# Performance work log

Measured on AMD Instinct MI355X. Metric: run time of the kernel, lower is better.

Reference implementation:

```python
"""Hybrid parallel-branch decoder layer (Griffin-style gated merge of three token mixers).

Inputs:
  x         (BATCH, SEQ, D_MODEL)  residual stream
  mem       (BATCH, MEM_LEN, D_MODEL) fixed memory tokens
  positions (BATCH, SEQ) int32 absolute positions used by rotary embeddings
  per-layer parameters stacked along a leading DEPTH axis
Output:
  (BATCH, SEQ, D_MODEL)

Per layer: h = RMSNorm(x); one combined input projection of h is partitioned into
  branch A: DSA sparse attention (lightweight ReLU indexer -> top-k key gather) + SiLU gate path
  branch B: multi-head latent attention (low-rank q / kv, decoupled rotary key) + SiLU gate path
  branch M: 4-head cross-attention into the memory tokens + SiLU gate path
  three per-channel sigmoid merge gates (one per branch)
Each branch output * silu(gate path) is projected to D_MODEL, the branches are merged by
their sigmoid gates, and one output projection returns to the residual stream.
"""
import jax, jax.numpy as jnp
from jax import lax
import numpy as np

D_MODEL = 1024
BATCH = 8
SEQ = 2048
DEPTH = 1

MEM_LEN = 256
ROPE_THETA = 500000.0
EPS = 1e-6
NEG = -1e30
Q_BLOCK = 128
N_BRANCH = 3
BRANCH_WIDTH = 512
A_HEADS = 8
A_HEAD_DIM = 64
A_ROT = A_HEAD_DIM // 4
IDX_HEADS = 8
IDX_DIM = 64
TOPK_MAX = 256
B_HEADS = 8
B_NOPE = 64
B_ROPE = 32
B_VDIM = 64
B_QK = B_NOPE + B_ROPE
B_Q_RANK = 384
B_KV_RANK = 256
M_HEADS = 4
M_HEAD_DIM = 128

SPLITS = (
    A_HEADS * A_HEAD_DIM,
    A_HEADS * A_HEAD_DIM,
    A_HEADS * A_HEAD_DIM,
    IDX_HEADS * IDX_DIM,
    IDX_DIM,
    IDX_HEADS,
    BRANCH_WIDTH,
    B_Q_RANK,
    B_KV_RANK,
    B_ROPE,
    BRANCH_WIDTH,
    M_HEADS * M_HEAD_DIM,
    BRANCH_WIDTH,
    N_BRANCH * D_MODEL,
)
D_IN = (4 * A_HEADS * A_HEAD_DIM + IDX_DIM + IDX_HEADS + BRANCH_WIDTH
        + B_Q_RANK + B_KV_RANK + B_ROPE + BRANCH_WIDTH
        + M_HEADS * M_HEAD_DIM + BRANCH_WIDTH + N_BRANCH * D_MODEL)


def rms_norm(x, g):
    xf = x.astype(jnp.float32)
    y = xf * lax.rsqrt(jnp.mean(xf * xf, axis=-1, keepdims=True) + EPS)
    return (y * g.astype(jnp.float32)).astype(x.dtype)


def rope_tables(positions, rot_dim):
    inv_freq = ROPE_THETA ** (-(jnp.arange(0, rot_dim, 2, dtype=jnp.float32) / rot_dim))
    ang = positions.astype(jnp.float32)[..., None] * inv_freq
    return jnp.cos(ang), jnp.sin(ang)


def rotate(x, cos, sin):
    half = x.shape[-1] // 2
    x1 = x[..., :half].astype(jnp.float32)
    x2 = x[..., half:].astype(jnp.float32)
    return jnp.concatenate([x1 * cos - x2 * sin, x2 * cos + x1 * sin], axis=-1).astype(x.dtype)


def partial_rope(x, cos, sin):
    rd = 2 * cos.shape[-1]
    return jnp.concatenate([rotate(x[..., :rd], cos, sin), x[..., rd:]], axis=-1)


def to_blocks(t, nb):
    b = t.shape[0]
    return jnp.moveaxis(t.reshape((b, nb, Q_BLOCK) + t.shape[2:]), 1, 0)


def from_blocks(t):
    t = jnp.moveaxis(t, 0, 1)
    return t.reshape((t.shape[0], t.shape[1] * t.shape[2]) + t.shape[3:])


def dsa_attention(q, k, v, qi, ki, wi):
    """q,k,v (B,S,H,D); qi (B,S,HI,DI); ki (B,S,DI); wi (B,S,HI). Causal top-k sparse attention."""
    b, s, h, d = q.shape
    nb = s // Q_BLOCK
    topk = min(TOPK_MAX, s // 4)
    key_pos = jnp.arange(s)
    ki_f = ki.astype(jnp.float32)
    scale = d ** -0.5

    def one_block(args):
        qb, qib, wib, start = args
        q_pos = start + jnp.arange(Q_BLOCK)
        causal = key_pos[None, :] <= q_pos[:, None]
        dots = jnp.einsum('bqhc,bsc->bhqs', qib.astype(jnp.float32), ki_f) * (IDX_DIM ** -0.5)
        index = jnp.einsum('bhqs,bqh->bqs', jax.nn.relu(dots),
                           wib.astype(jnp.float32) * (IDX_HEADS ** -0.5))
        index = jnp.where(causal[None], index, NEG)
        _, idx = lax.top_k(index, topk)
        valid = idx <= q_pos[None, :, None]
        k_sel = jax.vmap(lambda kb, ib: kb[ib])(k, idx)
        v_sel = jax.vmap(lambda vb, ib: vb[ib])(v, idx)
        sc = jnp.einsum('bqhd,bqkhd->bhqk', qb, k_sel).astype(jnp.float32) * scale
        sc = jnp.where(valid[:, None], sc, NEG)
        p = jax.nn.softmax(sc, axis=-1).astype(v.dtype)
        return jnp.einsum('bhqk,bqkhd->bqhd', p, v_sel)

    starts = jnp.arange(nb) * Q_BLOCK
    out = lax.map(one_block, (to_blocks(q, nb), to_blocks(qi, nb), to_blocks(wi, nb), starts))
    return from_blocks(out)


def causal_attention(q, k, v):
    """Dense causal attention swept over 128-query blocks. q,k (B,S,H,Dq); v (B,S,H,Dv)."""
    b, s, h, dq = q.shape
    nb = s // Q_BLOCK
    key_pos = jnp.arange(s)
    scale = dq ** -0.5

    def one_block(args):
        qb, start = args
        q_pos = start + jnp.arange(Q_BLOCK)
        sc = jnp.einsum('bqhd,bkhd->bhqk', qb, k).astype(jnp.float32) * scale
        sc = jnp.where((key_pos[None, :] <= q_pos[:, None])[None, None], sc, NEG)
        p = jax.nn.softmax(sc, axis=-1).astype(v.dtype)
        return jnp.einsum('bhqk,bkhd->bqhd', p, v)

    starts = jnp.arange(nb) * Q_BLOCK
    return from_blocks(lax.map(one_block, (to_blocks(q, nb), starts)))


def setup_inputs(seed: int = 0) -> dict:
    key = jax.random.key(seed)
    ks = jax.random.split(key, 24)
    f32 = jnp.float32

    def w(k, shape, fan_in):
        return jax.random.normal(k, shape, f32) * (fan_in ** -0.5)

    def gain(k, shape):
        return 1.0 + 0.02 * jax.random.normal(k, shape, f32)

    x = jax.random.normal(ks[0], (BATCH, SEQ, D_MODEL), f32)
    mem = jax.random.normal(ks[1], (BATCH, MEM_LEN, D_MODEL), f32)
    offsets = jax.random.randint(ks[2], (BATCH, 1), 0, 4096, dtype=jnp.int32)
    positions = offsets + jnp.arange(SEQ, dtype=jnp.int32)[None, :]
    return {
        "x": x,
        "mem": mem,
        "positions": positions,
        "g_norm": gain(ks[3], (DEPTH, D_MODEL)),
        "w_in": w(ks[4], (DEPTH, D_MODEL, D_IN), D_MODEL),
        "g_qn_a": gain(ks[5], (DEPTH, A_HEAD_DIM)),
        "g_kn_a": gain(ks[6], (DEPTH, A_HEAD_DIM)),
        "g_cq": gain(ks[7], (DEPTH, B_Q_RANK)),
        "g_ckv": gain(ks[8], (DEPTH, B_KV_RANK)),
        "w_uq": w(ks[9], (DEPTH, B_Q_RANK, B_HEADS * B_QK), B_Q_RANK),
        "w_ukv": w(ks[10], (DEPTH, B_KV_RANK, B_HEADS * (B_NOPE + B_VDIM)), B_KV_RANK),
        "g_qn_b": gain(ks[11], (DEPTH, B_QK)),
        "g_kn_b": gain(ks[12], (DEPTH, B_QK)),
        "g_mem": gain(ks[13], (DEPTH, D_MODEL)),
        "w_mem_kv": w(ks[14], (DEPTH, D_MODEL, 2 * M_HEADS * M_HEAD_DIM), D_MODEL),
        "g_qn_m": gain(ks[15], (DEPTH, M_HEAD_DIM)),
        "g_kn_m": gain(ks[16], (DEPTH, M_HEAD_DIM)),
        "w_branch": w(ks[17], (DEPTH, N_BRANCH, BRANCH_WIDTH, D_MODEL), BRANCH_WIDTH),
        "w_out": w(ks[18], (DEPTH, D_MODEL, D_MODEL), D_MODEL),
    }


def reference(x, mem, positions, g_norm, w_in, g_qn_a, g_kn_a, g_cq, g_ckv, w_uq, w_ukv,
              g_qn_b, g_kn_b, g_mem, w_mem_kv, g_qn_m, g_kn_m, w_branch, w_out):
    b, s, _ = x.shape
    m_len = mem.shape[1]
    cos_a, sin_a = rope_tables(positions, A_ROT)
    cos_b, sin_b = rope_tables(positions, B_ROPE)
    split_at = [int(o) for o in np.cumsum(SPLITS)[:-1]]

    for layer in range(DEPTH):
        h = rms_norm(x, g_norm[layer])
        proj = h @ w_in[layer]
        (q_a, k_a, v_a, q_i, k_i, w_i, z_a, c_q, c_kv, k_rope, z_b, q_m, z_m,
         gate_logits) = jnp.split(proj, split_at, axis=-1)

        q_a = partial_rope(rms_norm(q_a.reshape(b, s, A_HEADS, A_HEAD_DIM), g_qn_a[layer]),
                           cos_a[:, :, None], sin_a[:, :, None])
        k_a = partial_rope(rms_norm(k_a.reshape(b, s, A_HEADS, A_HEAD_DIM), g_kn_a[layer]),
                           cos_a[:, :, None], sin_a[:, :, None])
        v_a = v_a.reshape(b, s, A_HEADS, A_HEAD_DIM)
        q_i = partial_rope(q_i.reshape(b, s, IDX_HEADS, IDX_DIM), cos_a[:, :, None], sin_a[:, :, None])
        k_i = partial_rope(k_i, cos_a, sin_a)
        o_a = dsa_attention(q_a, k_a, v_a, q_i, k_i, w_i)

        q_b = (rms_norm(c_q, g_cq[layer]) @ w_uq[layer]).reshape(b, s, B_HEADS, B_QK)
        kv_b = (rms_norm(c_kv, g_ckv[layer]) @ w_ukv[layer]).reshape(b, s, B_HEADS, B_NOPE + B_VDIM)
        k_nope, v_b = kv_b[..., :B_NOPE], kv_b[..., B_NOPE:]
        k_b = jnp.concatenate(
            [k_nope, jnp.broadcast_to(k_rope[:, :, None, :], (b, s, B_HEADS, B_ROPE))], axis=-1)
        q_b = rms_norm(q_b, g_qn_b[layer])
        k_b = rms_norm(k_b, g_kn_b[layer])
        q_b = jnp.concatenate(
            [q_b[..., :B_NOPE], rotate(q_b[..., B_NOPE:], cos_b[:, :, None], sin_b[:, :, None])], axis=-1)
        k_b = jnp.concatenate(
            [k_b[..., :B_NOPE], rotate(k_b[..., B_NOPE:], cos_b[:, :, None], sin_b[:, :, None])], axis=-1)
        o_b = causal_attention(q_b, k_b, v_b)

        kv_m = (rms_norm(mem, g_mem[layer]) @ w_mem_kv[layer]).reshape(b, m_len, 2, M_HEADS, M_HEAD_DIM)
        k_m = rms_norm(kv_m[:, :, 0], g_kn_m[layer])
        v_m = kv_m[:, :, 1]
        q_m = rms_norm(q_m.reshape(b, s, M_HEADS, M_HEAD_DIM), g_qn_m[layer])
        sc_m = jnp.einsum('bqhd,bmhd->bhqm', q_m, k_m).astype(jnp.float32) * (M_HEAD_DIM ** -0.5)
        p_m = jax.nn.softmax(sc_m, axis=-1).astype(v_m.dtype)
        o_m = jnp.einsum('bhqm,bmhd->bqhd', p_m, v_m)

        ys = jnp.stack([
            o_a.reshape(b, s, BRANCH_WIDTH) * jax.nn.silu(z_a),
            o_b.reshape(b, s, BRANCH_WIDTH) * jax.nn.silu(z_b),
            o_m.reshape(b, s, BRANCH_WIDTH) * jax.nn.silu(z_m),
        ], axis=0)
        branch = jnp.einsum('nbsw,nwd->nbsd', ys, w_branch[layer])
        gates = jax.nn.sigmoid(
            gate_logits.reshape(b, s, N_BRANCH, D_MODEL).astype(jnp.float32)).astype(x.dtype)
        merged = jnp.einsum('bsnd,nbsd->bsd', gates, branch)
        x = x + merged @ w_out[layer]
    return x
```

## Files before the change

kernel.hip:

```cpp
#include <hip/hip_runtime.h>
#include <cstdio>
#include <cstdint>
namespace pg8 {
#define PG8_LAS __attribute__((address_space(3)))
typedef unsigned short bf16_t;
typedef short bf16x8 __attribute__((ext_vector_type(8)));
typedef float f32x4 __attribute__((ext_vector_type(4)));
typedef unsigned u32x4 __attribute__((ext_vector_type(4)));
constexpr int BM = 256, BK = 64, HALF = 128, HTB = HALF * BK * 2  , STAGE_BYTES = 8 * HTB, NXCD = 8, WGM = 8;

__host__ __device__ __forceinline__ int lds_byte(int r, int c) { const int st = (r >> 4) * 2 + (c >> 5), rr = r & 15, cc = c & 31, ob = rr * 64 + cc * 2; return st * 1024 + (ob ^ (((ob >> 9) & 1) << 5)); }
__host__ __device__ __forceinline__ void stage_rc(int b, int& R, int& C) { const int st = b / 1024, sb = b % 1024, swz = sb ^ (((sb >> 9) & 1) << 5); R = (st >> 1) * 16 + swz / 64; C = (st & 1) * 32 + (swz % 64) / 2; }
__host__ __device__ __forceinline__ int perm32(int rho) { const int n = rho >> 4, i = rho & 15; return 8 * (i >> 2) + 4 * n + (i & 3); }

struct Unit { int pm, pn; };
struct Gemm { const bf16_t* A; const bf16_t* Bt; int M, N, K, lda; };

struct StaticOrder {
    int nM, nN, nwg, G, c;
    __host__ __device__ void init(int M, int N, int G_, int c_) { nM = M / BM; nN = N / BM; nwg = nM * nN; G = G_; c = c_; }
    __host__ __device__ bool next(int i, Unit& u) const {
        const long L = (long)i * G + c; if (L >= nwg) return false;
        int wgid = (int)L; { const int q = nwg / NXCD, r = nwg % NXCD, xcd = wgid % NXCD, off = wgid / NXCD; wgid = (xcd < r ? xcd * (q + 1) : r * (q + 1) + (xcd - r) * q) + off; }
        const int nig = WGM * nN, gid = wgid / nig, fm = gid * WGM, gsz = (nM - fm) < WGM ? (nM - fm) : WGM;
// ... 263 lines not shown
    v2u* o8 = (v2u*)orow + lane;
#pragma unroll
    for (int j = 0; j < 4; ++j) { const f32x4 gg = gr[64 * j]; v2u w; w.x = pk2(v[j].x * rstd * gg.x, v[j].y * rstd * gg.y); w.y = pk2(v[j].z * rstd * gg.z, v[j].w * rstd * gg.w); o8[64 * j] = w; }
}

#define ROPE8(v, sub, c8, s8) do { _Pragma("unroll") for (int j_ = 0; j_ < 8; ++j_) { const float pv_ = __shfl_xor(v[j_], 1); \
        const float r0_ = v[j_] * c8[j_] - pv_ * s8[j_], r1_ = v[j_] * c8[j_] + pv_ * s8[j_]; v[j_] = (sub) == 0 ? r0_ : ((sub) == 1 ? r1_ : v[j_]); } } while (0)

__device__ __forceinline__ void post1_row(const bf16* Prow, bf16* Orow, const float* ra, const float* gqa, const float* gka, const float* gcq, const float* gckv, const float* gqm, float* WIrow, int lane) {
    const int sub = lane & 7;
    const v4u z4 = (v4u){0u, 0u, 0u, 0u};
    const v4u w_qa = *(const v4u*)(Prow + C_QA + 8 * lane);
    const v4u w_ka = *(const v4u*)(Prow + C_KA + 8 * lane);
    const v4u w_qi = *(const v4u*)(Prow + C_QI + 8 * lane);
    const v4u w_qm = *(const v4u*)(Prow + C_QM + 8 * lane);
    v4u w_ki = z4, w_cq = z4, w_ckv = z4; float w_wi = 0.f;
    if (lane < 8) { w_ki = *(const v4u*)(Prow + C_KI + 8 * lane); w_wi = bf1(Prow[C_WI + lane]); }
    if (lane < 48) w_cq = *(const v4u*)(Prow + C_CQ + 8 * lane);
    if (lane < 32) w_ckv = *(const v4u*)(Prow + C_CKV + 8 * lane);
    float c8[8], s8[8];
#pragma unroll
    for (int j = 0; j < 8; ++j) { c8[j] = ra[j]; s8[j] = ra[8 + j]; }
    float ga[8], gk[8], gm[8], gq[8], gc[8];
#pragma unroll
    for (int j = 0; j < 8; ++j) { ga[j] = gqa[8 * sub + j]; gk[j] = gka[8 * sub + j]; gm[j] = gqm[8 * (lane & 15) + j]; gq[j] = lane < 48 ? gcq[8 * lane + j] : 0.f; gc[j] = lane < 32 ? gckv[8 * lane + j] : 0.f; }
    { float v[8]; UNPACK8(w_qa, v); float ss = 0.f;
#pragma unroll
      for (int j = 0; j < 8; ++j) ss += v[j] * v[j];
      ss += __shfl_xor(ss, 1); ss += __shfl_xor(ss, 2); ss += __shfl_xor(ss, 4);
      const float rstd = 1.0f / sqrtf(ss * (1.f / 64.f) + EPS);
#pragma unroll
      for (int j = 0; j < 8; ++j) v[j] = v[j] * rstd * ga[j];
      ROPE8(v, sub, c8, s8);
#pragma unroll
      for (int j = 0; j < 8; ++j) v[j] *= SCALE_A;
      *(v4u*)(Orow + C_QA + 8 * lane) = PACK8(v); }
    { float v[8]; UNPACK8(w_ka, v); float ss = 0.f;
#pragma unroll
      for (int j = 0; j < 8; ++j) ss += v[j] * v[j];
      ss += __shfl_xor(ss, 1); ss += __shfl_xor(ss, 2); ss += __shfl_xor(ss, 4);
      const float rstd = 1.0f / sqrtf(ss * (1.f / 64.f) + EPS);
#pragma unroll
      for (int j = 0; j < 8; ++j) v[j] = v[j] * rstd * gk[j];
      ROPE8(v, sub, c8, s8);
      *(v4u*)(Orow + C_KA + 8 * lane) = PACK8(v); }
    { float v[8]; UNPACK8(w_qi, v);
      ROPE8(v, sub, c8, s8);
      *(v4u*)(Orow + C_QI + 8 * lane) = PACK8(v); }
    { float v[8]; UNPACK8(w_ki, v);
      ROPE8(v, sub, c8, s8);
      if (lane < 8) *(v4u*)(Orow + C_KI + 8 * lane) = PACK8(v); }
    if (lane < 8) WIrow[lane] = w_wi * SCALE_I;
    { float v[8]; UNPACK8(w_cq, v); float ss = 0.f;
#pragma unroll
      for (int j = 0; j < 8; ++j) ss += v[j] * v[j];
      ss = wave_sum(ss); const float rstd = 1.0f / sqrtf(ss * (1.f / 384.f) + EPS);
      if (lane < 48) {
#pragma unroll
          for (int j = 0; j < 8; ++j) v[j] = v[j] * rstd * gq[j];
          *(v4u*)(Orow + C_CQ + 8 * lane) = PACK8(v); } }
    { float v[8]; UNPACK8(w_ckv, v); float ss = 0.f;
#pragma unroll
      for (int j = 0; j < 8; ++j) ss += v[j] * v[j];
      ss = wave_sum(ss); const float rstd = 1.0f / sqrtf(ss * (1.f / 256.f) + EPS);
      if (lane < 32) {
#pragma unroll
          for (int j = 0; j < 8; ++j) v[j] = v[j] * rstd * gc[j];
          *(v4u*)(Orow + C_CKV + 8 * lane) = PACK8(v); } }
    { float v[8]; UNPACK8(w_qm, v); float ss = 0.f;
#pragma unroll
      for (int j = 0; j < 8; ++j) ss += v[j] * v[j];
      ss += __shfl_xor(ss, 1); ss += __shfl_xor(ss, 2); ss += __shfl_xor(ss, 4); ss += __shfl_xor(ss, 8);
      const float rstd = 1.0f / sqrtf(ss * (1.f / 128.f) + EPS);
#pragma unroll
      for (int j = 0; j < 8; ++j) v[j] = v[j] * rstd * gm[j] * SCALE_M;
      *(v4u*)(Orow + C_QM + 8 * lane) = PACK8(v); }
}

__device__ __forceinline__ void km_row(bf16* row, const float* gkm, int lane) {
    v4u w = *(const v4u*)(row + 8 * lane); float v[8]; UNPACK8(w, v); float ss = 0.f;
#pragma unroll
    for (int j = 0; j < 8; ++j) ss += v[j] * v[j];
    ss += __shfl_xor(ss, 1); ss += __shfl_xor(ss, 2); ss += __shfl_xor(ss, 4); ss += __shfl_xor(ss, 8);
    const float rstd = 1.0f / sqrtf(ss * (1.f / 128.f) + EPS);
#pragma unroll
    for (int j = 0; j < 8; ++j) v[j] = v[j] * rstd * gkm[8 * (lane & 15) + j];
    *(v4u*)(row + 8 * lane) = PACK8(v);
}

__device__ __forceinline__ void transpose_v(const bf16* src, int pitch, int col0, int hstride, int H, int DV, int S, int nb, bf16* dst, int gw, int NGW, int lane) {
    const int ndq = DV / 64, nsc = S / 64, ntask = nb * H * nsc * ndq;
    for (int task = gw; task < ntask; task += NGW) {
        int x = task; const int dq = x % ndq; x /= ndq; const int sc = x % nsc; x /= nsc; const int h = x % H; const int b = x / H;
        const int s = sc * 64 + lane;
        const bf16* srow = src + (size_t)(b * S + s) * pitch + col0 + h * hstride + dq * 64;
        bf16* drow = dst + ((size_t)((b * H + h) * DV + dq * 64)) * S + s;
        v4u wv[8];
#pragma unroll
        for (int c = 0; c < 8; ++c) wv[c] = *(const v4u*)(srow + 8 * c);
#pragma unroll
        for (int c = 0; c < 8; ++c) { const v4u w = wv[c];
            drow[(size_t)(8 * c + 0) * S] = (bf16)(w.x & 0xffffu); drow[(size_t)(8 * c + 1) * S] = (bf16)(w.x >> 16);
            drow[(size_t)(8 * c + 2) * S] = (bf16)(w.y & 0xffffu); drow[(size_t)(8 * c + 3) * S] = (bf16)(w.y >> 16);
            drow[(size_t)(8 * c + 4) * S] = (bf16)(w.z & 0xffffu); drow[(size_t)(8 * c + 5) * S] = (bf16)(w.z >> 16);
            drow[(size_t)(8 * c + 6) * S] = (bf16)(w.w & 0xffffu); drow[(size_t)(8 * c + 7) * S] = (bf16)(w.w >> 16); }
    }
}

__device__ __forceinline__ void post2_row(const bf16* QBrow, bf16* QOrow, const bf16* KVBrow, const bf16* Prow, bf16* KBrow, const float* rb, const float* gq, const float* gk, LAS float* scr, int lane) {
    const int hd = lane >> 3, d0 = 12 * (lane & 7);
    float vq[12], vk[12], gqv[12], gkv[12], cc[12], sn[12];
    { const v2u* p = (const v2u*)(QBrow + 12 * lane);
      const v2u w0 = p[0], w1 = p[1], w2 = p[2];
      bf16 kr[12];
#pragma unroll
      for (int e = 0; e < 12; ++e) { const int d = d0 + e; kr[e] = d < 64 ? KVBrow[hd * 128 + d] : Prow[C_KR + d - 64]; }
#pragma unroll
      for (int e = 0; e < 12; ++e) { const int d = d0 + e; gqv[e] = gq[d]; gkv[e] = gk[d]; const int i = (d - 64) & 15; cc[e] = d < 64 ? 1.f : rb[i]; sn[e] = d < 64 ? 0.f : rb[16 + i]; }
      vq[0] = bflo(w0.x); vq[1] = bfhi(w0.x); vq[2] = bflo(w0.y); vq[3] = bfhi(w0.y); vq[4] = bflo(w1.x); vq[5] = bfhi(w1.x); vq[6] = bflo(w1.y); vq[7] = bfhi(w1.y);
      vq[8] = bflo(w2.x); vq[9] = bfhi(w2.x); vq[10] = bflo(w2.y); vq[11] = bfhi(w2.y);
#pragma unroll
      for (int e = 0; e < 12; ++e) vk[e] = bf1(kr[e]); }
    float sq = 0.f, sk = 0.f;
#pragma unroll
    for (int e = 0; e < 12; ++e) { sq += vq[e] * vq[e]; sk += vk[e] * vk[e]; }
    sq += __shfl_xor(sq, 1); sq += __shfl_xor(sq, 2); sq += __shfl_xor(sq, 4);
    sk += __shfl_xor(sk, 1); sk += __shfl_xor(sk, 2); sk += __shfl_xor(sk, 4);
    const float rq = 1.0f / sqrtf(sq * (1.f / 96.f) + EPS), rk = 1.0f / sqrtf(sk * (1.f / 96.f) + EPS);
#pragma unroll
    for (int e = 0; e < 12; ++e) { vq[e] = vq[e] * rq * gqv[e]; vk[e] = vk[e] * rk * gkv[e]; scr[12 * lane + e] = vq[e]; scr[768 + 12 * lane + e] = vk[e]; }
    LDS_WAIT(); asm volatile("" ::: "memory");
    float oq[12], ok[12];
#pragma unroll
    for (int e = 0; e < 12; ++e) { const int d = d0 + e;
        if (d < 64) { oq[e] = vq[e]; ok[e] = vk[e]; }
        else { const bool first = d < 80; const int off = first ? 16 : -16; const float pq = scr[12 * lane + e + off], pk = scr[768 + 12 * lane + e + off];
               oq[e] = first ? vq[e] * cc[e] - pq * sn[e] : vq[e] * cc[e] + pq * sn[e];
               ok[e] = first ? vk[e] * cc[e] - pk * sn[e] : vk[e] * cc[e] + pk * sn[e]; }
        oq[e] *= SCALE_B; }
    LDS_WAIT(); asm volatile("" ::: "memory");
    v2u* q = (v2u*)(QOrow + 12 * lane); v2u* k = (v2u*)(KBrow + 12 * lane);
#pragma unroll
    for (int i = 0; i < 3; ++i) { v2u w; w.x = pk2(oq[4 * i], oq[4 * i + 1]); w.y = pk2(oq[4 * i + 2], oq[4 * i + 3]); q[i] = w;
                                  v2u u; u.x = pk2(ok[4 * i], ok[4 * i + 1]); u.y = pk2(ok[4 * i + 2], ok[4 * i + 3]); k[i] = u; }
}

__device__ __forceinline__ int next_unit(unsigned* ctr, volatile LAS int* slot) {
    __syncthreads();
    if (threadIdx.x == 0) *slot = (int)atomicAdd(ctr, 1u);
    __syncthreads();
    return *slot;
}

constexpr int SCP = 2052;
__device__ __forceinline__ unsigned ord_key(float v) { const unsigned b = __float_as_uint(v); return b ^ ((unsigned)((int)b >> 31) | 0x80000000u); }
__device__ __forceinline__ void indexer_unit(LAS float* sc, const bf16* P, const float* WI, unsigned* MASK, int bb, int tb) {
    int tid_ = threadIdx.x; asm volatile("" : "+v"(tid_));
    const int tid = tid_, lane = tid & 63, w = __builtin_amdgcn_readfirstlane(tid >> 6);
    const int n = lane & 15, g = lane >> 4;
    const int rowbase = bb * SEQ, t0 = tb * 16;
    for (int rp1 = 0; rp1 < REP_IDX1; ++rp1) {
        bf16x8 qf[8][2]; float wq[8];
        const bf16* qrow = P + (size_t)(rowbase + t0 + n) * PP + C_QI + 8 * g;
#pragma unroll
        for (int h = 0; h < 8; ++h) {
            qf[h][0] = *(const bf16x8*)(qrow + h * 64);
            qf[h][1] = *(const bf16x8*)(qrow + h * 64 + 32);
            wq[h] = WI[(size_t)(rowbase + t0 + n) * 8 + h];
        }
        const int ntile = tb + 1;
        const int nmine = (ntile - w + 7) >> 3;
        const int ngrp = (nmine + 3) >> 2;
        const bf16* kbase = P + (size_t)(rowbase + n) * PP + C_KI + 8 * g;
        bf16x8 kb[2][4][2];
#define IDX_LOAD(BUF, GRP) do { _Pragma("unroll") for (int j_ = 0; j_ < 4; ++j_) { const int tile_ = w + 8 * (4 * (GRP) + j_); const int tl_ = tile_ < ntile ? tile_ : 0; \
            const bf16* kr_ = kbase + (size_t)(16 * tl_) * PP; kb[BUF][j_][0] = *(const bf16x8*)(kr_); kb[BUF][j_][1] = *(const bf16x8*)(kr_ + 32); } } while (0)
#define IDX_COMP(BUF, GRP) do { _Pragma("unroll") for (int j_ = 0; j_ < 4; ++j_) { const int tile_ = w + 8 * (4 * (GRP) + j_); if (tile_ < ntile) { \
            f32x4 idx_ = (f32x4){0.f, 0.f, 0.f, 0.f}; \
            _Pragma("unroll") for (int h_ = 0; h_ < 8; ++h_) { f32x4 a_ = (f32x4){0.f, 0.f, 0.f, 0.f}; \
                a_ = __builtin_amdgcn_mfma_f32_16x16x32_bf16(kb[BUF][j_][0], qf[h_][0], a_, 0, 0, 0); \
                a_ = __builtin_amdgcn_mfma_f32_16x16x32_bf16(kb[BUF][j_][1], qf[h_][1], a_, 0, 0, 0); \
                _Pragma("unroll") for (int i_ = 0; i_ < 4; ++i_) idx_[i_] = __builtin_fmaf(wq[h_], __builtin_fmaxf(a_[i_], 0.f), idx_[i_]); } \
            *(LAS f32x4*)(sc + n * SCP + 16 * tile_ + 4 * g) = idx_; } } } while (0)
        if (ngrp > 0) IDX_LOAD(0, 0);
        for (int gp = 0; gp < ngrp; gp += 2) {
            if (gp + 1 < ngrp) IDX_LOAD(1, gp + 1);
            IDX_COMP(0, gp);
            if (gp + 1 < ngrp) { if (gp + 2 < ngrp) IDX_LOAD(0, gp + 2); IDX_COMP(1, gp + 1); }
        }
#undef IDX_LOAD
#undef IDX_COMP
    }
    __syncthreads();
    for (int qq2 = 0; qq2 < 2 * REP_SEL; ++qq2) { const int qq = qq2 & 1;
        const int q = 2 * w + qq, t = t0 + q;
        unsigned* mrow = MASK + (size_t)(rowbase + t) * 64;
        if (t < 256) {
            unsigned word;
            if (32 * lane + 31 <= t) word = 0xffffffffu; else if (32 * lane > t) word = 0u; else word = (1u << (t - 32 * lane + 1)) - 1u;
            mrow[lane] = word;
        } else {
            unsigned u[32];
            const LAS float* srow = sc + q * SCP;
#pragma unroll
            for (int r = 0; r < 32; ++r) { const int key = 64 * r + lane; u[r] = 0u; if (64 * r <= t) { const float v = srow[key]; u[r] = key <= t ? ord_key(v) : 0u; } }
            unsigned Pv = 0u; bool exact = false;
#pragma unroll 1
            for (int bit = 31; bit >= 0; --bit) {
                const unsigned cand = Pv | (1u << bit);
                int cnt = 0;
#pragma unroll
                for (int r = 0; r < 32; ++r) { cnt += __popcll(__ballot(u[r] >= cand)); if ((r & 3) == 3) __builtin_amdgcn_sched_barrier(0); }
                if (cnt >= 256) Pv = cand;
                if (cnt == 256) { exact = true; break; }
            }
            const unsigned Pg = exact ? Pv - 1u : Pv;
            int cgt = 0;
#pragma unroll
            for (int r = 0; r < 32; ++r) { cgt += __popcll(__ballot(u[r] > Pg)); if ((r & 3) == 3) __builtin_amdgcn_sched_barrier(0); }
            int need = exact ? 0 : 256 - cgt;
            unsigned long long mine = 0ull;
#pragma unroll
            for (int r = 0; r < 32; ++r) {
                unsigned long long sel = __ballot(u[r] > Pg);
                if (need > 0) {
                    unsigned long long eq = __ballot(u[r] == Pv);
                    const int c = __popcll(eq);
                    if (c <= need) { sel |= eq; need -= c; }
                    else { while (need > 0) { const unsigned long long low = eq & (~eq + 1ull); sel |= low; eq ^= low; --need; } }
                }
                if (lane == r) mine = sel;
                __builtin_amdgcn_sched_barrier(0);
            }
            if (lane < 32) ((unsigned long long*)mrow)[lane] = mine;
        }
    }
    __syncthreads();
}

__device__ __forceinline__ int crow(int r, int hi) { return (r & 3) + 8 * (r >> 2) + 4 * hi; }
template <int DQK, int DV, int MODE>
__device__ __forceinline__ void attn_unit(LAS unsigned char* lds, const bf16* Qb, int qpitch, const bf16* Kb, int kpitch, const bf16* VTb, int skv,
                                          const unsigned* maskb, const bf16* Zb, bf16* Ob, int q0) {
    constexpr int KP = DQK + 8, VP = 72;
    LAS bf16* Ks = (LAS bf16*)lds; LAS bf16* Vs = Ks + 64 * KP;
    constexpr int CPR = DQK / 8;
    constexpr int NCK = 64 * CPR, NCV = DV * 8;
    constexpr int RK = (NCK + 511) / 512, RV = (NCV + 511) / 512;
    constexpr int NKS = DQK / 16, NMT = DV / 32;
    int tid_ = threadIdx.x; asm volatile("" : "+v"(tid_));
    const int tid = tid_, lane = tid & 63, w = __builtin_amdgcn_readfirstlane(tid >> 6), r = lane & 31, hh = lane >> 5;
    const int NT = MODE == 0 ? skv / 64 : (q0 + 256) / 64;
    const int qlo = q0 + 32 * w;
    bf16x8 qf[NKS];
    { const bf16* qrow = Qb + (size_t)(qlo + r) * qpitch + 8 * hh;
#pragma unroll
      for (int ks = 0; ks < NKS; ++ks) qf[ks] = *(const bf16x8*)(qrow + 16 * ks); }
    f32x16 o[NMT];
#pragma unroll
    for (int mt = 0; mt < NMT; ++mt)
#pragma unroll
        for (int i = 0; i < 16; ++i) o[mt][i] = 0.f;
    float m_run = NEGF, l_run = 0.f;
    v4u kreg[RK], vreg[RV];
#define ATT_PREFETCH(tile_) do { \
        _Pragma("unroll") for (int i_ = 0; i_ < RK; ++i_) { const int c_ = tid + 512 * i_; if (c_ < NCK) { const int row_ = c_ / CPR, cc_ = c_ % CPR; kreg[i_] = *(const v4u*)(Kb + (size_t)(64 * (tile_) + row_) * kpitch + 8 * cc_); } } \
        _Pragma("unroll") for (int i_ = 0; i_ < RV; ++i_) { const int c_ = tid + 512 * i_; if (c_ < NCV) { const int d_ = c_ >> 3, cc_ = c_ & 7; vreg[i_] = *(const v4u*)(VTb + (size_t)d_ * skv + 64 * (tile_) + 8 * cc_); } } } while (0)
    ATT_PREFETCH(0);
    for (int tile = 0; tile < NT; ++tile) {
        __syncthreads();
#pragma unroll
        for (int i = 0; i < RK; ++i) { const int c = tid + 512 * i; if (c < NCK) { const int row = c / CPR, cc = c % CPR; *(LAS v4u*)(Ks + row * KP + 8 * cc) = kreg[i]; } }
#pragma unroll
        for (int i = 0; i < RV; ++i) { const int c = tid + 512 * i; if (c < NCV) { const int d = c >> 3, cc = c & 7; *(LAS v4u*)(Vs + d * VP + 8 * cc) = vreg[i]; } }
        __syncthreads();
        if (tile + 1 < NT) ATT_PREFETCH(tile + 1);
        if (MODE != 0 && 64 * tile > qlo + 31) continue;
        unsigned mw0 = 0u, mw1 = 0u;
        if (MODE == 2) { const v2u mm = *(const v2u*)(maskb + (size_t)(qlo + r) * 64 + 2 * tile); mw0 = mm.x >> (4 * hh); mw1 = mm.y >> (4 * hh); }
        f32x16 s0, s1;
#pragma unroll
        for (int i = 0; i < 16; ++i) { s0[i] = 0.f; s1[i] = 0.f; }
#pragma unroll
        for (int ks = 0; ks < NKS; ++ks) {
            const bf16x8 a0 = *(const LAS bf16x8*)(Ks + r * KP + 16 * ks + 8 * hh);
            const bf16x8 a1 = *(const LAS bf16x8*)(Ks + (32 + r) * KP + 16 * ks + 8 * hh);
            s0 = __builtin_amdgcn_mfma_f32_32x32x16_bf16(a0, qf[ks], s0, 0, 0, 0);
            s1 = __builtin_amdgcn_mfma_f32_32x32x16_bf16(a1, qf[ks], s1, 0, 0, 0);
        }
        if (MODE == 1) {
            if (64 * tile + 63 > qlo) { const int qg = qlo + r;
#pragma unroll
                for (int i = 0; i < 16; ++i) { const int key = 64 * tile + crow(i, hh); if (key > qg) s0[i] = NEGF; if (key + 32 > qg) s1[i] = NEGF; } }
        }
        if (MODE == 2) {
#pragma unroll
            for (int i = 0; i < 16; ++i) { const int bit = (i & 3) + 8 * (i >> 2); if (!((mw0 >> bit) & 1u)) s0[i] = NEGF; if (!((mw1 >> bit) & 1u)) s1[i] = NEGF; }
        }
        float mx = s0[0];
#pragma unroll
        for (int i = 1; i < 16; ++i) mx = __builtin_fmaxf(mx, s0[i]);
#pragma unroll
        for (int i = 0; i < 16; ++i) mx = __builtin_fmaxf(mx, s1[i]);
        mx = __builtin_fmaxf(mx, __shfl_xor(mx, 32));
        const float m_new = __builtin_fmaxf(m_run, mx);
        const float alpha = __builtin_amdgcn_exp2f(m_run - m_new);
        m_run = m_new;
        float ls = 0.f;
#pragma unroll
        for (int i = 0; i < 16; ++i) { s0[i] = __builtin_amdgcn_exp2f(s0[i] - m_new); s1[i] = __builtin_amdgcn_exp2f(s1[i] - m_new); ls += s0[i] + s1[i]; }
        l_run = l_run * alpha + ls;
#pragma unroll
        for (int mt = 0; mt < NMT; ++mt)
#pragma unroll
            for (int i = 0; i < 16; ++i) o[mt][i] *= alpha;
        v4u pf[2][2];
#pragma unroll
        for (int s = 0; s < 2; ++s) {
            pf[0][s] = (v4u){pk2(s0[8 * s], s0[8 * s + 1]), pk2(s0[8 * s + 2], s0[8 * s + 3]), pk2(s0[8 * s + 4], s0[8 * s + 5]), pk2(s0[8 * s + 6], s0[8 * s + 7])};
            pf[1][s] = (v4u){pk2(s1[8 * s], s1[8 * s + 1]), pk2(s1[8 * s + 2], s1[8 * s + 3]), pk2(s1[8 * s + 4], s1[8 * s + 5]), pk2(s1[8 * s + 6], s1[8 * s + 7])};
        }
#pragma unroll
        for (int mt = 0; mt < NMT; ++mt)
#pragma unroll
            for (int p = 0; p < 2; ++p)
#pragma unroll
                for (int s = 0; s < 2; ++s) {
                    const LAS bf16* vp = Vs + (32 * mt + r) * VP + 32 * p + 16 * s + 4 * hh;
                    const s16x4 lo = *(const LAS s16x4*)(vp), hi = *(const LAS s16x4*)(vp + 8);
                    const bf16x8 a = (bf16x8){lo[0], lo[1], lo[2], lo[3], hi[0], hi[1], hi[2], hi[3]};
                    o[mt] = __builtin_amdgcn_mfma_f32_32x32x16_bf16(a, __builtin_bit_cast(bf16x8, pf[p][s]), o[mt], 0, 0, 0);
                }
    }
#undef ATT_PREFETCH
    const float l_tot = l_run + __shfl_xor(l_run, 32);
    const float inv = 1.0f / l_tot;
    const size_t row = (size_t)(qlo + r);
#pragma unroll
    for (int mt = 0; mt < NMT; ++mt)
#pragma unroll
        for (int g4 = 0; g4 < 4; ++g4) {
            const int d = 32 * mt + 8 * g4 + 4 * hh;
            float ov[4];
#pragma unroll
            for (int i = 0; i < 4; ++i) ov[i] = o[mt][4 * g4 + i] * inv;
            if (Zb) { const v2u zw = *(const v2u*)(Zb + row * PP + d); const float z[4] = {bflo(zw.x), bfhi(zw.x), bflo(zw.y), bfhi(zw.y)};
#pragma unroll
                for (int i = 0; i < 4; ++i) ov[i] *= z[i] / (1.0f + __expf(-z[i])); }
            v2u ow; ow.x = pk2(ov[0], ov[1]); ow.y = pk2(ov[2], ov[3]);
            *(v2u*)(Ob + row * PP + d) = ow;
        }
}

__device__ __forceinline__ bf16* gate_row(bf16* G0, bf16* G1, size_t row) { return row < 8192 ? G0 + row * 3072 : G1 + (row - 8192) * 3072; }
struct EpiZG {
    static constexpr bool PERM = true, AFTER_DRAIN = false;
    bf16* P; bf16* G0; bf16* G1;
    __device__ __forceinline__ void operator()(const pg8::f32x4 (&acc)[2][2][4][2], const pg8::Unit& u, int wr, int wc, int fr, int fq) const {
        const int row0 = u.pm * 256 + wr * 64 + fr, cl = wc * 32 + 8 * fq;
        const bool isz = u.pn < 4;
        const int ycol = (u.pn < 2 ? C_YA : C_YB) + (u.pn & 1) * 256, gcol = (u.pn - 4) * 256;
#pragma unroll
        for (int ai = 0; ai < 2; ++ai)
#pragma unroll
            for (int m = 0; m < 4; ++m) { const size_t row = (size_t)(row0 + ai * 128 + m * 16);
#pragma unroll
                for (int bj = 0; bj < 2; ++bj) {
                    const pg8::f32x4 v0 = acc[ai][bj][m][0], v1 = acc[ai][bj][m][1];
                    float rr[8] = {v0[0], v0[1], v0[2], v0[3], v1[0], v1[1], v1[2], v1[3]};
                    if (isz) { bf16* dst = P + row * PP + ycol + cl + bj * 128; const v4u old = *(const v4u*)dst; float yv[8]; UNPACK8(old, yv);
#pragma unroll
                        for (int e = 0; e < 8; ++e) rr[e] = yv[e] * (rr[e] / (1.0f + __expf(-rr[e])));
                        *(v4u*)dst = PACK8(rr); }
                    else { bf16* dst = gate_row(G0, G1, row) + gcol + cl + bj * 128;
#pragma unroll
                        for (int e = 0; e < 8; ++e) rr[e] = 1.0f / (1.0f + __expf(-rr[e]));
                        *(v4u*)dst = PACK8(rr); } } }
    }
};
struct EpiMerge {
    static constexpr bool PERM = true, AFTER_DRAIN = false;
    bf16* Mg; bf16* G0; bf16* G1; int nbr;
    __device__ __forceinline__ void operator()(const pg8::f32x4 (&acc)[2][2][4][2], const pg8::Unit& u, int wr, int wc, int fr, int fq) const {
        const int row0 = u.pm * 256 + wr * 64 + fr, col0 = u.pn * 256 + wc * 32 + 8 * fq;
#pragma unroll
        for (int ai = 0; ai < 2; ++ai)
#pragma unroll
            for (int m = 0; m < 4; ++m) { const size_t row = (size_t)(row0 + ai * 128 + m * 16);
// ... 278 lines not shown
```

Measured before the change: 975.2 us.

## Rewrite top-k selection as bit-sliced radix select with transposed keys per lane

The indexer top-k mask selection now has each lane own 32 consecutive keys, read from a padded LDS layout with a pitch of 33. It applies a 32x32 bit transpose in registers so that each u[j] holds bit-plane j of the lane's keys. The threshold search becomes a per-bit-plane radix select: population counts are reduced across the wavefront with six ballots, and ties are resolved with a prefix scan. This replaces the earlier 32-iteration ballot loop over all keys, and each lane writes its own mask word directly. The score stores are split into scalar writes to fit the padded layout, and the row pitch changes. This adds a register-heavy transpose and possible register pressure.

```diff
diff --git a/kernel.hip b/kernel.hip
--- a/kernel.hip
+++ b/kernel.hip
@@ -439,7 +439,7 @@
     return *slot;
 }
 
-constexpr int SCP = 2052;
+constexpr int SCP = 2112;
 __device__ __forceinline__ unsigned ord_key(float v) { const unsigned b = __float_as_uint(v); return b ^ ((unsigned)((int)b >> 31) | 0x80000000u); }
 __device__ __forceinline__ void indexer_unit(LAS float* sc, const bf16* P, const float* WI, unsigned* MASK, int bb, int tb) {
     int tid_ = threadIdx.x; asm volatile("" : "+v"(tid_));
@@ -468,7 +468,7 @@
                 a_ = __builtin_amdgcn_mfma_f32_16x16x32_bf16(kb[BUF][j_][0], qf[h_][0], a_, 0, 0, 0); \
                 a_ = __builtin_amdgcn_mfma_f32_16x16x32_bf16(kb[BUF][j_][1], qf[h_][1], a_, 0, 0, 0); \
                 _Pragma("unroll") for (int i_ = 0; i_ < 4; ++i_) idx_[i_] = __builtin_fmaf(wq[h_], __builtin_fmaxf(a_[i_], 0.f), idx_[i_]); } \
-            *(LAS f32x4*)(sc + n * SCP + 16 * tile_ + 4 * g) = idx_; } } } while (0)
+            { const int k0_ = 16 * tile_ + 4 * g; LAS float* d_ = sc + n * SCP + k0_ + (k0_ >> 5); d_[0] = idx_[0]; d_[1] = idx_[1]; d_[2] = idx_[2]; d_[3] = idx_[3]; } } } } while (0)
         if (ngrp > 0) IDX_LOAD(0, 0);
         for (int gp = 0; gp < ngrp; gp += 2) {
             if (gp + 1 < ngrp) IDX_LOAD(1, gp + 1);
@@ -479,48 +479,42 @@
 #undef IDX_COMP
     }
     __syncthreads();
+#pragma unroll 1
     for (int qq2 = 0; qq2 < 2 * REP_SEL; ++qq2) { const int qq = qq2 & 1;
         const int q = 2 * w + qq, t = t0 + q;
         unsigned* mrow = MASK + (size_t)(rowbase + t) * 64;
-        if (t < 256) {
-            unsigned word;
-            if (32 * lane + 31 <= t) word = 0xffffffffu; else if (32 * lane > t) word = 0u; else word = (1u << (t - 32 * lane + 1)) - 1u;
-            mrow[lane] = word;
-        } else {
-            unsigned u[32];
-            const LAS float* srow = sc + q * SCP;
-#pragma unroll
-            for (int r = 0; r < 32; ++r) { const int key = 64 * r + lane; u[r] = 0u; if (64 * r <= t) { const float v = srow[key]; u[r] = key <= t ? ord_key(v) : 0u; } }
-            unsigned Pv = 0u; bool exact = false;
-#pragma unroll 1
-            for (int bit = 31; bit >= 0; --bit) {
-                const unsigned cand = Pv | (1u << bit);
-                int cnt = 0;
-#pragma unroll
-                for (int r = 0; r < 32; ++r) { cnt += __popcll(__ballot(u[r] >= cand)); if ((r & 3) == 3) __builtin_amdgcn_sched_barrier(0); }
-                if (cnt >= 256) Pv = cand;
-                if (cnt == 256) { exact = true; break; }
-            }
-            const unsigned Pg = exact ? Pv - 1u : Pv;
-            int cgt = 0;
-#pragma unroll
-            for (int r = 0; r < 32; ++r) { cgt += __popcll(__ballot(u[r] > Pg)); if ((r & 3) == 3) __builtin_amdgcn_sched_barrier(0); }
-            int need = exact ? 0 : 256 - cgt;
-            unsigned long long mine = 0ull;
-#pragma unroll
-            for (int r = 0; r < 32; ++r) {
-                unsigned long long sel = __ballot(u[r] > Pg);
-                if (need > 0) {
-                    unsigned long long eq = __ballot(u[r] == Pv);
-                    const int c = __popcll(eq);
-                    if (c <= need) { sel |= eq; need -= c; }
-                    else { while (need > 0) { const unsigned long long low = eq & (~eq + 1ull); sel |= low; eq ^= low; --need; } }
-                }
-                if (lane == r) mine = sel;
-                __builtin_amdgcn_sched_barrier(0);
-            }
-            if (lane < 32) ((unsigned long long*)mrow)[lane] = mine;
-        }
+        const int nv = t - 32 * lane + 1;
+        const unsigned valid = nv >= 32 ? 0xffffffffu : (nv <= 0 ? 0u : ((1u << nv) - 1u));
+        if (t < 256) { mrow[lane] = valid; continue; }
+        unsigned u[32];
+        const LAS float* srow = sc + q * SCP + 33 * lane;
+#pragma unroll
+        for (int r = 0; r < 32; ++r) { const float v = srow[r]; u[r] = ((valid >> r) & 1u) ? ord_key(v) : 0u; }
+#pragma unroll
+        for (int si = 0; si < 5; ++si) { const int sft = 16 >> si;
+            const unsigned msk = si == 0 ? 0x0000ffffu : (si == 1 ? 0x00ff00ffu : (si == 2 ? 0x0f0f0f0fu : (si == 3 ? 0x33333333u : 0x55555555u)));
+#pragma unroll
+            for (int k = 0; k < 32; ++k) if (!(k & sft)) { const unsigned tt = ((u[k] >> sft) ^ u[k + sft]) & msk; u[k + sft] ^= tt; u[k] ^= tt << sft; } }
+        unsigned alive = valid, sel = 0u; int need = 256;
+#pragma unroll
+        for (int j = 31; j >= 0; --j) {
+            const unsigned ones = alive & u[j];
+            const unsigned cl = (unsigned)__popc(ones);
+            int c = 0;
+#pragma unroll
+            for (int bt = 0; bt < 6; ++bt) c += __popcll(__ballot((cl >> bt) & 1u)) << bt;
+            if (c >= need) { alive = ones; if (c == need) { sel |= ones; need = 0; break; } }
+            else { need -= c; sel |= ones; alive &= ~u[j]; }
+        }
+        if (need > 0) {
+            const int cnt = __popc(alive); int inc = cnt;
+#pragma unroll
+            for (int d = 1; d < 64; d <<= 1) { const int o = __shfl_up(inc, d); if (lane >= d) inc += o; }
+            int k = need - (inc - cnt); k = k < 0 ? 0 : (k > cnt ? cnt : k);
+            unsigned m = alive;
+            for (int i = 0; i < k; ++i) { const unsigned low = m & (0u - m); sel |= low; m ^= low; }
+        }
+        mrow[lane] = sel;
     }
     __syncthreads();
 }
```

Result: faster. 948.2 us (-2.8%).
